# Optimization experiments

Hardware: AMD Instinct MI355X
Metric: run time of the kernel (lower is better)

The kernel has to match this reference:

```python
import jax
import jax.numpy as jnp
from jax import lax
import numpy as np


D_MODEL = 4096
BATCH = 1
SEQ = 8192
DEPTH = 1

CHUNK = 64
Q_BLOCK = 128
EPS = 1e-6
D_MIX = D_MODEL
LRU_WIDTH = D_MIX // 2
LRU_BLOCKS = 16
LRU_BLOCK_DIM = LRU_WIDTH // LRU_BLOCKS
CONV_WIDTH = 4
LRU_C = 8.0
MLA_HEADS = 16
QK_NOPE_DIM = 128
QK_ROPE_DIM = 64
QK_HEAD_DIM = QK_NOPE_DIM + QK_ROPE_DIM
V_HEAD_DIM = (D_MIX - LRU_WIDTH) // MLA_HEADS
Q_LORA_RANK = 1024
KV_LORA_RANK = 512
ROPE_THETA = 10000.0
D_FF = ((8 * D_MODEL // 3 + 255) // 256) * 256
IN_SPLITS = (LRU_WIDTH, LRU_WIDTH, Q_LORA_RANK, KV_LORA_RANK, QK_ROPE_DIM)
IN_COLS = sum(IN_SPLITS)
N_MOD = 6


def rms_norm(x, g):
    xf = x.astype(jnp.float32)
    y = xf * lax.rsqrt(jnp.mean(xf * xf, axis=-1, keepdims=True) + EPS)
    return (y * g.astype(jnp.float32)).astype(x.dtype)


def split_cols(t, sizes):
    offs = np.cumsum(sizes)[:-1].tolist()
    return jnp.split(t, offs, axis=-1)


def causal_depthwise_conv(x, w, b):
    S = x.shape[1]
    xp = jnp.pad(x, ((0, 0), (CONV_WIDTH - 1, 0), (0, 0)))
    y = b
    for k in range(CONV_WIDTH):
        y = y + xp[:, k:k + S, :] * w[k]
    return y


def block_diag_linear(x, w, b):
    B, S, _ = x.shape
    xb = x.reshape(B, S, LRU_BLOCKS, LRU_BLOCK_DIM)
    return jnp.einsum('bsni,nij->bsnj', xb, w).reshape(B, S, LRU_WIDTH) + b


def rg_lru(x, w_a, b_a, w_x, b_x, lam):
    r = jax.nn.sigmoid(block_diag_linear(x, w_a, b_a).astype(jnp.float32))
    i = jax.nn.sigmoid(block_diag_linear(x, w_x, b_x).astype(jnp.float32))
    log_a = -LRU_C * r * jax.nn.softplus(-lam.astype(jnp.float32))
    a = jnp.exp(log_a)
    u = jnp.sqrt(-jnp.expm1(2.0 * log_a)) * (i * x.astype(jnp.float32))

    def combine(left, right):
        a1, b1 = left
        a2, b2 = right
        return a1 * a2, a2 * b1 + b2

    _, h = lax.associative_scan(combine, (a, u), axis=1)
    return h.astype(x.dtype)


def rope_angles(positions):
    inv_freq = ROPE_THETA ** (-jnp.arange(0, QK_ROPE_DIM, 2, dtype=jnp.float32) / QK_ROPE_DIM)
    ang = positions.astype(jnp.float32)[..., None] * inv_freq
    return jnp.cos(ang), jnp.sin(ang)


def apply_rope(x, cos, sin):
    xf = x.astype(jnp.float32)
    x1, x2 = jnp.split(xf, 2, axis=-1)
    return jnp.concatenate([x1 * cos - x2 * sin, x2 * cos + x1 * sin], axis=-1).astype(x.dtype)


def mla(q_lat, kv_lat, k_rope, positions, g_q, w_q_up, g_kv, w_kv_up):
    B, S, _ = q_lat.shape
    q = jnp.dot(rms_norm(q_lat, g_q), w_q_up).reshape(B, S, MLA_HEADS, QK_HEAD_DIM)
    q_nope, q_pe = q[..., :QK_NOPE_DIM], q[..., QK_NOPE_DIM:]
    kv = jnp.dot(rms_norm(kv_lat, g_kv), w_kv_up).reshape(B, S, MLA_HEADS, QK_NOPE_DIM + V_HEAD_DIM)
    k_nope, v = kv[..., :QK_NOPE_DIM], kv[..., QK_NOPE_DIM:]
    cos, sin = rope_angles(positions)
    q_pe = apply_rope(q_pe, cos[:, :, None, :], sin[:, :, None, :])
    k_pe = apply_rope(k_rope, cos, sin)
    scale = QK_HEAD_DIM ** -0.5
    nqb = S // Q_BLOCK
    qn = q_nope.reshape(B, nqb, Q_BLOCK, MLA_HEADS, QK_NOPE_DIM).transpose(1, 0, 2, 3, 4)
    qp = q_pe.reshape(B, nqb, Q_BLOCK, MLA_HEADS, QK_ROPE_DIM).transpose(1, 0, 2, 3, 4)
    k_chunk = jnp.arange(S) // CHUNK

    def block(args):
        qb, qn_b, qp_b = args
        s = (jnp.einsum('bqhd,bkhd->bhqk', qn_b, k_nope)
             + jnp.einsum('bqhr,bkr->bhqk', qp_b, k_pe)).astype(jnp.float32) * scale
        q_chunk = (qb * Q_BLOCK + jnp.arange(Q_BLOCK)) // CHUNK
        mask = k_chunk[None, :] <= q_chunk[:, None]
        s = jnp.where(mask[None, None], s, -jnp.inf)
        p = jax.nn.softmax(s, axis=-1)
        return jnp.einsum('bhqk,bkhd->bqhd', p.astype(v.dtype), v)

    o = lax.map(block, (jnp.arange(nqb), qn, qp))
    return o.transpose(1, 0, 2, 3, 4).reshape(B, S, MLA_HEADS * V_HEAD_DIM)


def setup_inputs(seed: int = 0) -> dict:
    key = jax.random.key(seed)
    ks = jax.random.split(key, 32)

    def nrm(k, shape, scale):
        return jax.random.normal(k, shape, jnp.float32) * scale

    def gain(k, n):
        return 1.0 + 0.02 * jax.random.normal(k, (DEPTH, n), jnp.float32)

    x = jax.random.normal(ks[0], (BATCH, SEQ, D_MODEL), jnp.float32)
    c = jax.random.normal(ks[1], (BATCH, D_MODEL), jnp.float32)
    offset = jax.random.randint(ks[2], (BATCH, 1), 0, 4096, dtype=jnp.int32)
    positions = (offset + jnp.arange(SEQ, dtype=jnp.int32)[None, :]).astype(jnp.int32)
    u = jax.random.uniform(ks[3], (DEPTH, LRU_WIDTH), jnp.float32, minval=0.9, maxval=0.999)
    s = u ** (1.0 / LRU_C)
    lru_lambda = jnp.log(s) - jnp.log1p(-s)
    return {
        'x': x,
        'c': c,
        'positions': positions,
        'w_mod': nrm(ks[4], (DEPTH, D_MODEL, N_MOD * D_MODEL), 0.5 * D_MODEL ** -0.5),
        'b_mod': nrm(ks[5], (DEPTH, N_MOD * D_MODEL), 0.02),
        'g_pre_mix': gain(ks[6], D_MODEL),
        'w_in': nrm(ks[7], (DEPTH, D_MODEL, IN_COLS), D_MODEL ** -0.5),
        'conv_w': nrm(ks[8], (DEPTH, CONV_WIDTH, LRU_WIDTH), CONV_WIDTH ** -0.5),
        'conv_b': nrm(ks[9], (DEPTH, LRU_WIDTH), 0.02),
        'lru_w_a': nrm(ks[10], (DEPTH, LRU_BLOCKS, LRU_BLOCK_DIM, LRU_BLOCK_DIM), LRU_BLOCK_DIM ** -0.5),
        'lru_b_a': nrm(ks[11], (DEPTH, LRU_WIDTH), 0.02),
        'lru_w_x': nrm(ks[12], (DEPTH, LRU_BLOCKS, LRU_BLOCK_DIM, LRU_BLOCK_DIM), LRU_BLOCK_DIM ** -0.5),
        'lru_b_x': nrm(ks[13], (DEPTH, LRU_WIDTH), 0.02),
        'lru_lambda': lru_lambda,
        'g_q_lat': gain(ks[14], Q_LORA_RANK),
        'w_q_up': nrm(ks[15], (DEPTH, Q_LORA_RANK, MLA_HEADS * QK_HEAD_DIM), Q_LORA_RANK ** -0.5),
        'g_kv_lat': gain(ks[16], KV_LORA_RANK),
        'w_kv_up': nrm(ks[17], (DEPTH, KV_LORA_RANK, MLA_HEADS * (QK_NOPE_DIM + V_HEAD_DIM)), KV_LORA_RANK ** -0.5),
        'g_lru_out': gain(ks[18], LRU_WIDTH),
        'g_mla_out': gain(ks[19], MLA_HEADS * V_HEAD_DIM),
        'w_out': nrm(ks[20], (DEPTH, D_MIX, D_MODEL), D_MIX ** -0.5),
        'g_post_mix': gain(ks[21], D_MODEL),
        'g_pre_ffn': gain(ks[22], D_MODEL),
        'w_gate': nrm(ks[23], (DEPTH, D_MODEL, D_FF), D_MODEL ** -0.5),
        'w_up': nrm(ks[24], (DEPTH, D_MODEL, D_FF), D_MODEL ** -0.5),
        'w_down': nrm(ks[25], (DEPTH, D_FF, D_MODEL), D_FF ** -0.5),
        'g_post_ffn': gain(ks[26], D_MODEL),
    }


def reference(x, c, positions, w_mod, b_mod, g_pre_mix, w_in, conv_w, conv_b, lru_w_a, lru_b_a,
              lru_w_x, lru_b_x, lru_lambda, g_q_lat, w_q_up, g_kv_lat, w_kv_up, g_lru_out, g_mla_out,
              w_out, g_post_mix, g_pre_ffn, w_gate, w_up, w_down, g_post_ffn):
    for l in range(DEPTH):
        mod = jnp.dot(jax.nn.silu(c), w_mod[l]) + b_mod[l]
        sh_a, sc_a, gt_a, sh_f, sc_f, gt_f = [m[:, None, :] for m in jnp.split(mod, N_MOD, axis=-1)]

        h = rms_norm(x, g_pre_mix[l]) * (1.0 + sc_a) + sh_a
        proj = jnp.dot(h, w_in[l])
        xr, gr, q_lat, kv_lat, k_rope = split_cols(proj, IN_SPLITS)
        xr = causal_depthwise_conv(xr, conv_w[l], conv_b[l])
        y_lru = rg_lru(xr, lru_w_a[l], lru_b_a[l], lru_w_x[l], lru_b_x[l], lru_lambda[l]) * jax.nn.gelu(gr)
        y_mla = mla(q_lat, kv_lat, k_rope, positions, g_q_lat[l], w_q_up[l], g_kv_lat[l], w_kv_up[l])
        y = jnp.concatenate([rms_norm(y_lru, g_lru_out[l]), rms_norm(y_mla, g_mla_out[l])], axis=-1)
        y = jnp.dot(y, w_out[l])
        x = x + gt_a * rms_norm(y, g_post_mix[l])

        h = rms_norm(x, g_pre_ffn[l]) * (1.0 + sc_f) + sh_f
        f = jnp.dot(jax.nn.silu(jnp.dot(h, w_gate[l])) * jnp.dot(h, w_up[l]), w_down[l])
        x = x + gt_f * rms_norm(f, g_post_ffn[l])
    return x
```

## Files before the change

kernel.hip:

```cpp
#include <hip/hip_runtime.h>
#include <cstdio>
#include <cstdint>

#ifndef LAUNCH_LIST
#define LAUNCH_LIST {0, 12}
#endif

#define LAS __attribute__((address_space(3)))
#define GAS __attribute__((address_space(1)))
typedef unsigned short bf16_t;
typedef short bf16x8 __attribute__((ext_vector_type(8)));
typedef float f32x4 __attribute__((ext_vector_type(4)));
typedef float f32x2 __attribute__((ext_vector_type(2)));
typedef float f32x16 __attribute__((ext_vector_type(16)));
typedef unsigned u32x4 __attribute__((ext_vector_type(4)));
typedef unsigned u32x2 __attribute__((ext_vector_type(2)));
typedef short s16x4 __attribute__((ext_vector_type(4)));

constexpr int S_ = 8192, DM = 4096, NIN = 5696, NINP = 5888, LRUW = 2048, QL = 1024, KVL = 512, ROPE = 64;
constexpr int NH = 16, NOPE = 128, VD = 128, DFF = 11008, NGU = 2 * DFF, NMOD = 6 * DM;
constexpr int COL_GR = 2048, COL_QL = 4096, COL_KVL = 5120, COL_KR = 5632;
constexpr float EPS = 1e-6f;
constexpr float QSCALE = 0.07216878364870322f * 1.4426950408889634f;

// ... 188 lines not shown
                    u32x4 w1, w2; w1.x = cvt_pk_bf16(o1[0], o1[1]); w1.y = cvt_pk_bf16(o1[2], o1[3]); w1.z = cvt_pk_bf16(o1[4], o1[5]); w1.w = cvt_pk_bf16(o1[6], o1[7]);
                    w2.x = cvt_pk_bf16(o2[0], o2[1]); w2.y = cvt_pk_bf16(o2[2], o2[3]); w2.z = cvt_pk_bf16(o2[4], o2[5]); w2.w = cvt_pk_bf16(o2[6], o2[7]);
                    *(u32x4*)rowp = w1; *(u32x4*)(rowp + 32) = w2; }
        }
    }
};
struct EpiGU {
    bf16_t* H;
    __device__ __forceinline__ void operator()(const f32x4 (&acc)[2][2][4][2], const Unit& u, int wr, int wc, int fr, int fq) const {
        const int row0 = u.pm * BM + wr * 64 + fr, col0 = u.pn * HALF + wc * 32 + 8 * fq;
#pragma unroll
        for (int ai = 0; ai < 2; ++ai)
#pragma unroll
            for (int m = 0; m < 4; ++m) { bf16_t* rowp = H + (size_t)(row0 + ai * HALF + m * 16) * DFF + col0;
                float h[8];
#pragma unroll
                for (int n = 0; n < 2; ++n)
#pragma unroll
                    for (int e = 0; e < 4; ++e) { const float gv = acc[ai][0][m][n][e], uv = acc[ai][1][m][n][e]; h[4 * n + e] = gv * __builtin_amdgcn_rcpf(1.0f + __expf(-gv)) * uv; }
                u32x4 w; w.x = cvt_pk_bf16(h[0], h[1]); w.y = cvt_pk_bf16(h[2], h[3]); w.z = cvt_pk_bf16(h[4], h[5]); w.w = cvt_pk_bf16(h[6], h[7]);
                *(u32x4*)rowp = w; }
    }
};
}

constexpr size_t MiB = 1u << 20;
constexpr size_t WS_CTL = 0, CTL_ZERO_BYTES = 1 * MiB;
constexpr size_t WS_MODP = 1 * MiB;
constexpr size_t WS_MOD = 3 * MiB;
constexpr size_t WS_CS = 4 * MiB;
constexpr size_t WS_RSQ = 6 * MiB;
constexpr size_t WS_RSKV = 6 * MiB + 65536;
constexpr size_t WS_RS1 = 6 * MiB + 131072;
constexpr size_t WS_CA = 7 * MiB;
constexpr size_t WS_CH = 7 * MiB + 512 * 1024;
constexpr size_t WS_WIN = 8 * MiB;
constexpr size_t WS_WQ = 54 * MiB;
constexpr size_t WS_WKV = 60 * MiB;
constexpr size_t WS_WG = 64 * MiB;
constexpr size_t WS_WOUT = 66 * MiB;
constexpr size_t WS_WGU = 98 * MiB;
constexpr size_t WS_WDN = 270 * MiB;
constexpr size_t WS_XN = 356 * MiB;
constexpr size_t WS_PROJ = 420 * MiB;
constexpr size_t WS_XC = 512 * MiB;
constexpr size_t WS_QN = 544 * MiB;
constexpr size_t WS_QPE = 576 * MiB;
constexpr size_t WS_KT = 592 * MiB;
constexpr size_t WS_VT = 624 * MiB;
constexpr size_t WS_KPE = 656 * MiB;
constexpr size_t WS_HLOC = 658 * MiB;
constexpr size_t WS_PP = 690 * MiB;
constexpr size_t WS_Y = 722 * MiB;
constexpr size_t WS_YO = 786 * MiB;
constexpr size_t WS_H = 850 * MiB;
constexpr size_t WS_F = 1022 * MiB;
constexpr size_t WS_END = 1086 * MiB;
constexpr int CW_BAR = 4096;

constexpr int RING_OFF = 0, RING_BYTES = 131072;
constexpr int FILL_OFF = 131072;
constexpr int LDS_BYTES = 163840;
constexpr int LDSCTL_OFF = 135168;
constexpr int NWAVES = 8;

#define LDS_WAIT() asm volatile("s_waitcnt lgkmcnt(0)" ::: "memory")
#define VM_WAIT() asm volatile("s_waitcnt vmcnt(0)" ::: "memory")

#define XB_TMO      128
#define XB_XCNT(j)  (256  + 64 * (j))
#define XB_XSUB(j)  (1280 + 64 * (j))
#define XB_XGEN(j)  (2304 + 64 * (j))
#define XB_TOP      3328
#define XB_TOPGEN   3392
#define XCD_BAR_WORDS 3456
#define XB_SPIN_CAP (1u << 18)
__device__ __forceinline__ unsigned xb_ld(unsigned* p)              { return __hip_atomic_load(p, __ATOMIC_RELAXED, __HIP_MEMORY_SCOPE_AGENT); }
__device__ __forceinline__ unsigned xb_add(unsigned* p, unsigned v) { return __hip_atomic_fetch_add(p, v, __ATOMIC_RELAXED, __HIP_MEMORY_SCOPE_AGENT); }
__device__ __forceinline__ unsigned xb_xcc_id() { return (unsigned)__builtin_amdgcn_s_getreg((3 << 11) | 20) & 0xFu; }
#define XB_SPIN(cond, bar) do { unsigned _sp = 0; while (cond) { __builtin_amdgcn_s_sleep(1); \
    if ((++_sp & 255u) == 0u) { if (xb_ld(&(bar)[XB_TMO])) break; if (_sp > XB_SPIN_CAP) { atomicAdd(&(bar)[XB_TMO], 1u); break; } } } } while (0)
struct XcdBarrier { unsigned* bar; unsigned x; unsigned* st; };
__device__ __forceinline__ XcdBarrier xcd_barrier_post(unsigned* bar, unsigned* st) {
    XcdBarrier b; b.bar = bar; b.x = xb_xcc_id(); b.st = st;
    if (threadIdx.x == 0) (void)xb_add(&bar[XB_XCNT(b.x)], 1u);
    return b;
}
__device__ __forceinline__ void xcd_barrier_complete(unsigned* bar, unsigned x, unsigned& nloc, unsigned& nx) {
    const unsigned G = gridDim.x * gridDim.y * gridDim.z;
    unsigned sum, cnt, mine, sp = 0u;
    for (;;) {
        sum = 0u; cnt = 0u; mine = 0u;
#pragma unroll
        for (unsigned j = 0; j < 16; ++j) { const unsigned c = xb_ld(&bar[XB_XCNT(j)]); sum += c; cnt += (c > 0u) ? 1u : 0u; mine = (j == x) ? c : mine; }
        if (sum == G) break;
        __builtin_amdgcn_s_sleep(1);
        if ((++sp & 255u) == 0u) { if (xb_ld(&bar[XB_TMO])) break; if (sp > XB_SPIN_CAP) { atomicAdd(&bar[XB_TMO], 1u); break; } }
    }
    nloc = mine > 0u ? mine : 1u; nx = cnt > 0u ? cnt : 1u;
}
__device__ __forceinline__ void xcd_barrier(const XcdBarrier& b) {
    asm volatile("s_waitcnt vmcnt(0)" ::: "memory");
    __syncthreads();
    if (threadIdx.x == 0) {
        unsigned* bar = b.bar;
        __builtin_amdgcn_s_waitcnt(0);
        unsigned nloc = xb_ld(&b.st[0]), nx = xb_ld(&b.st[1]);
        if (nloc == 0u) { xcd_barrier_complete(bar, b.x, nloc, nx); __hip_atomic_store(&b.st[0], nloc, __ATOMIC_RELAXED, __HIP_MEMORY_SCOPE_AGENT); __hip_atomic_store(&b.st[1], nx, __ATOMIC_RELAXED, __HIP_MEMORY_SCOPE_AGENT); }
        const unsigned old = xb_add(&bar[XB_XSUB(b.x)], 1u);
        const unsigned gen = old / nloc;
        if (old + 1u == (gen + 1u) * nloc) {
            __builtin_amdgcn_fence(__ATOMIC_RELEASE, "agent");
            asm volatile("s_waitcnt vmcnt(0)" ::: "memory");
            const unsigned og = xb_add(&bar[XB_TOP], 1u);
            const unsigned tg = og / nx;
            if (og + 1u == (tg + 1u) * nx) xb_add(&bar[XB_TOPGEN], 1u);
            else XB_SPIN(xb_ld(&bar[XB_TOPGEN]) == tg, bar);
            __builtin_amdgcn_fence(__ATOMIC_ACQUIRE, "agent");
            xb_add(&bar[XB_XGEN(b.x)], 1u);
            asm volatile("s_waitcnt vmcnt(0)" ::: "memory");
        } else {
            XB_SPIN(xb_ld(&bar[XB_XGEN(b.x)]) == gen, bar);
            __builtin_amdgcn_fence(__ATOMIC_ACQUIRE, "agent");
            asm volatile("s_waitcnt vmcnt(0)" ::: "memory");
        }
    }
    __syncthreads();
}

struct Frame {
    LAS unsigned char* lds;
    int wave, vcu, G;
    float* out;
    unsigned char* ws;
};
#define WSP(T, off) ((T*)(F.ws + (off)))
__device__ __forceinline__ int lane_id() { return (int)__builtin_amdgcn_mbcnt_hi(~0u, __builtin_amdgcn_mbcnt_lo(~0u, 0u)); }
template <int OFF> __device__ __forceinline__ const float* arg_ptr() {
    unsigned long long p; const unsigned long long k = (unsigned long long)__builtin_amdgcn_kernarg_segment_ptr();
    asm volatile("s_load_dwordx2 %0, %1, %2\n\ts_waitcnt lgkmcnt(0)" : "=s"(p) : "s"(k), "i"(OFF));
    return (const float*)p;
}
#define INP(i) arg_ptr<8 * (i)>()

constexpr int WDN_KB_P0A = 56;
constexpr int WGU_KB_P0A = 46;
struct TrIt { const float* src; bf16_t* dst; const float* ks; int ldw, K; };
__device__ __forceinline__ void tr_load(const TrIt& t, f32x4 (&v)[8], int lane) {
    const int kr = lane >> 3, c4 = lane & 7;
#pragma unroll
    for (int i = 0; i < 8; ++i) v[i] = __builtin_nontemporal_load((const GAS f32x4*)(t.src + (size_t)(kr + 8 * i) * t.ldw + 4 * c4));
}
__device__ __forceinline__ void tr_put(const TrIt& t, f32x4 (&v)[8], LAS float* scr, int lane) {
    const int kr = lane >> 3, c4 = lane & 7;
    if (t.ks) {
#pragma unroll
        for (int i = 0; i < 8; ++i) v[i] *= t.ks[kr + 8 * i];
    }
#pragma unroll
    for (int i = 0; i < 8; ++i) { LAS float* d = scr + (kr + 8 * i) * 33 + 4 * c4; d[0] = v[i][0]; d[1] = v[i][1]; d[2] = v[i][2]; d[3] = v[i][3]; }
    LDS_WAIT(); asm volatile("" ::: "memory");
    const int c = lane & 7;
#pragma unroll
    for (int j = 0; j < 4; ++j) { const int n = (lane >> 3) + 8 * j; const LAS float* s = scr + (8 * c) * 33 + n;
        u32x4 o; o.x = cvt_pk_bf16(s[0 * 33], s[1 * 33]); o.y = cvt_pk_bf16(s[2 * 33], s[3 * 33]); o.z = cvt_pk_bf16(s[4 * 33], s[5 * 33]); o.w = cvt_pk_bf16(s[6 * 33], s[7 * 33]);
        *(GAS u32x4*)(t.dst + (size_t)n * t.K + 8 * c) = o; }
    LDS_WAIT(); asm volatile("" ::: "memory");
}
__device__ __forceinline__ TrIt tr_mk(const float* W, int ldw, int c0, bf16_t* WT, int K, int n0, int k0, const float* kscale) {
    TrIt t; t.src = W + (size_t)k0 * ldw + c0; t.dst = WT + (size_t)n0 * K + k0; t.ks = kscale ? kscale + k0 : nullptr; t.ldw = ldw; t.K = K; return t; }
__device__ __forceinline__ TrIt tr_plain(const float* W, int N, bf16_t* WT, int K, int r, int kb0 = 0) { const int nnb = N / 32, nb = r % nnb, kb = kb0 + r / nnb; return tr_mk(W, N, nb * 32, WT, K, nb * 32, kb * 64, nullptr); }
#define TR_RUN(DECODE, first, stride, count, scr) do { const int ln_ = lane_id(); f32x4 va_[8], vb_[8]; TrIt cur_, nxt_; int r_ = (first); \
        if (r_ < (count)) { { const int r = r_; cur_ = (DECODE); } tr_load(cur_, va_, ln_); } \
        for (; r_ < (count); r_ += (stride)) { const bool hn_ = r_ + (stride) < (count); \
            if (hn_) { { const int r = r_ + (stride); nxt_ = (DECODE); } tr_load(nxt_, vb_, ln_); } \
            tr_put(cur_, va_, (scr), ln_); \
            if (hn_) { cur_ = nxt_; _Pragma("unroll") for (int i_ = 0; i_ < 8; ++i_) va_[i_] = vb_[i_]; } } } while (0)
__device__ __forceinline__ TrIt wgu_item(const float* wg, const float* wu, bf16_t* WT, int r, int kb0) {
    const int nb = r % 688, kb = kb0 + r / 688, t = nb >> 3, q = nb & 7;
    return tr_mk((q < 4) ? wg : wu, DFF, t * 128 + (q & 3) * 32, WT, DM, nb * 32, kb * 64, nullptr); }
__device__ __forceinline__ TrIt p0a_decode(Frame& F, int r) {
    constexpr int I_WIN = (NIN / 32) * (DM / 64), I_WQ = 96 * (QL / 64), I_WKV = 128 * (KVL / 64), I_WGU = (NGU / 32) * WGU_KB_P0A;
    if (r < I_WIN) return tr_plain(INP(6), NIN, WSP(bf16_t, WS_WIN), DM, r);
    r -= I_WIN;
    if (r < I_WQ) { const int nb = r % 96, kb = r / 96; int src;
        if (nb < 64) src = (nb >> 2) * 192 + (nb & 3) * 32; else { const int q = nb - 64, T = q >> 3, half = (q >> 2) & 1, hh = q & 3; src = (4 * T + hh) * 192 + 128 + half * 32; }
        return tr_mk(INP(15), NH * 192, src, WSP(bf16_t, WS_WQ), QL, nb * 32, kb * 64, INP(14)); }
    r -= I_WQ;
    if (r < I_WKV) { const int nb = r % 128, kb = r / 128; return tr_mk(INP(17), NH * 256, nb * 32, WSP(bf16_t, WS_WKV), KVL, nb * 32, kb * 64, INP(16)); }
    r -= I_WKV;
    if (r < I_WGU) return wgu_item(INP(23), INP(24), WSP(bf16_t, WS_WGU), r, 0);
    r -= I_WGU;
    if (r < 128 * WDN_KB_P0A) return tr_plain(INP(25), DM, WSP(bf16_t, WS_WDN), DFF, r);
    r -= 128 * WDN_KB_P0A;
    { const int kb = r & 1, jb = (r >> 1) & 3, gate = (r >> 3) & 1, n = r >> 4;
      return tr_mk((gate ? INP(11) : INP(9)) + (size_t)n * 16384, 128, jb * 32, WSP(bf16_t, WS_WG) + (size_t)(n * 256 + gate * 128) * 128, 128, jb * 32, kb * 64, nullptr); }
}
__device__ __forceinline__ void p0a_prep(Frame& F) {
    LAS float* scr = (LAS float*)(F.lds + RING_OFF + F.wave * 16384);
    const int gw = F.vcu * NWAVES + F.wave, NGW = F.G * NWAVES;
    {
        const float* cvec = INP(1); const GAS f32x4* W4 = (const GAS f32x4*)INP(3); f32x4* MP = WSP(f32x4, WS_MODP);
        for (int task = gw; task < 96 * 16; task += NGW) {
            const int cg = task % 96, ks = task / 96;
            f32x4 acc = (f32x4){0.f, 0.f, 0.f, 0.f};
            const GAS f32x4* wp = W4 + (size_t)(ks * 256) * (NMOD / 4) + cg * 64 + lane_id();
#pragma unroll 8
            for (int k = 0; k < 256; ++k) { const float cv = cvec[ks * 256 + k]; const float sv = cv / (1.0f + __expf(-cv)); acc += __builtin_nontemporal_load(wp + (size_t)k * (NMOD / 4)) * sv; }
            MP[(size_t)ks * (NMOD / 4) + cg * 64 + lane_id()] = acc;
        }
    }
    {
        const int* pos = (const int*)INP(2); f32x2* CS = WSP(f32x2, WS_CS);
        for (int idx = gw * 64 + lane_id(); idx < S_ * 32; idx += NGW * 64) {
            const int t = idx >> 5, j = idx & 31;
            const float inv = (float)exp(-(double)j * (9.210340371976184 / 32.0));
            const float ang = (float)pos[t] * inv;
            const double rev = (double)ang * 0.15915494309189535; const double fr = rev - rint(rev);
            const float frf = (float)fr;
            CS[idx] = (f32x2){__builtin_amdgcn_cosf(frf), __builtin_amdgcn_sinf(frf)};
        }
    }
    constexpr int NITEMS = (NIN / 32) * (DM / 64) + 96 * (QL / 64) + 128 * (KVL / 64) + (NGU / 32) * WGU_KB_P0A + 128 * WDN_KB_P0A + 16 * 2 * 4 * 2;
    TR_RUN(p0a_decode(F, r), gw, NGW, NITEMS, scr);
}

__device__ __forceinline__ float mod_col(const float* MP, const float* bmod, int col) {
    float s = bmod[col];
#pragma unroll
    for (int ks = 0; ks < 16; ++ks) s += MP[(size_t)ks * NMOD + col];
    return s;
}
__device__ __forceinline__ void p0b_xn(Frame& F) {
    const float* MP = WSP(float, WS_MODP); const float* bmod = INP(4);
    LAS float* cA = (LAS float*)(F.lds + RING_OFF); LAS float* cB = cA + DM;
    for (int ch = (F.wave * 64 + lane_id()); ch < DM; ch += NWAVES * 64) { const float sh = mod_col(MP, bmod, ch), sc = mod_col(MP, bmod, DM + ch); cA[ch] = INP(5)[ch] * (1.0f + sc); cB[ch] = sh; }
    { float* MOD = WSP(float, WS_MOD); for (int i = blockIdx.x * (NWAVES * 64) + (F.wave * 64 + lane_id()); i < NMOD; i += F.G * NWAVES * 64) MOD[i] = mod_col(MP, bmod, i); }
    __syncthreads();
    const int gw = F.vcu * NWAVES + F.wave, NGW = F.G * NWAVES;
    for (int row = gw; row < S_; row += NGW) {
        const GAS f32x4* xr = (const GAS f32x4*)(INP(0) + (size_t)row * DM) + lane_id();
        f32x4 v[16]; float s = 0.f;
#pragma unroll
        for (int j = 0; j < 16; ++j) { v[j] = xr[64 * j]; s += (v[j][0] * v[j][0] + v[j][1] * v[j][1]) + (v[j][2] * v[j][2] + v[j][3] * v[j][3]); }
        const float rstd = 1.0f / sqrtf(wave_sum(s) * (1.0f / DM) + EPS);
        u32x2* o8 = (u32x2*)(WSP(bf16_t, WS_XN) + (size_t)row * DM) + lane_id();
#pragma unroll
        for (int j = 0; j < 16; ++j) { const f32x4 a = *(const LAS f32x4*)(cA + 4 * (lane_id() + 64 * j)), b = *(const LAS f32x4*)(cB + 4 * (lane_id() + 64 * j));
            const f32x4 h = v[j] * rstd * a + b; u32x2 w; w.x = cvt_pk_bf16(h[0], h[1]); w.y = cvt_pk_bf16(h[2], h[3]); o8[64 * j] = w; }
    }
    __syncthreads();
}

__device__ __forceinline__ void p2_thin(Frame& F) {
    const int gw = F.vcu * NWAVES + F.wave, NGW = F.G * NWAVES;
    const bf16_t* PROJ = WSP(bf16_t, WS_PROJ);
    for (int row = gw; row < S_; row += NGW) {
        const bf16_t* pr = PROJ + (size_t)row * NINP;
        { const u32x4* q = (const u32x4*)(pr + COL_QL) + 2 * lane_id(); float s = 0.f;
#pragma unroll
          for (int i = 0; i < 2; ++i) { const u32x4 w = q[i];
#pragma unroll
            for (int e = 0; e < 4; ++e) { const float a = bflo(w[e]), b = bfhi(w[e]); s += a * a + b * b; } }
          s = wave_sum(s); if (lane_id() == 0) WSP(float, WS_RSQ)[row] = 1.0f / sqrtf(s * (1.0f / QL) + EPS); }
        { const u32x4 w = ((const u32x4*)(pr + COL_KVL))[lane_id()]; float s = 0.f;
#pragma unroll
          for (int e = 0; e < 4; ++e) { const float a = bflo(w[e]), b = bfhi(w[e]); s += a * a + b * b; }
          s = wave_sum(s); if (lane_id() == 0) WSP(float, WS_RSKV)[row] = 1.0f / sqrtf(s * (1.0f / KVL) + EPS); }
        if (lane_id() < 32) { const float x1 = bf1(pr[COL_KR + lane_id()]), x2 = bf1(pr[COL_KR + 32 + lane_id()]); const f32x2 c = WSP(f32x2, WS_CS)[(size_t)row * 32 + lane_id()];
            bf16_t* kp = WSP(bf16_t, WS_KPE) + (size_t)(row >> 6) * 4096 + (row & 63) * 8; const int d = lane_id();
            kp[(d >> 3) * 512 + (d & 7)] = (bf16_t)(cvt_pk_bf16(x1 * c[0] - x2 * c[1], 0.f) & 0xffffu); kp[((32 + d) >> 3) * 512 + (d & 7)] = (bf16_t)(cvt_pk_bf16(x2 * c[0] + x1 * c[1], 0.f) & 0xffffu); }
    }
    const float* cw = INP(7); const float* cb = INP(8);
    for (int item = gw * 64 + lane_id(); item < (S_ / 16) * (LRUW / 8); item += NGW * 64) {
        const int t0 = (item >> 8) * 16, ch0 = (item & 255) * 8;
        const GAS bf16_t* xp = (const GAS bf16_t*)PROJ + (size_t)t0 * NINP + ch0;
        u32x4 xr[19];
#pragma unroll
        for (int i = 0; i < 19; ++i) xr[i] = (t0 - 3 + i >= 0) ? *(const GAS u32x4*)(xp + (ptrdiff_t)(i - 3) * NINP) : (u32x4){0u, 0u, 0u, 0u};
        f32x4 wq[4][2], bq[2];
#pragma unroll
        for (int k = 0; k < 4; ++k) { wq[k][0] = *(const f32x4*)(cw + k * LRUW + ch0); wq[k][1] = *(const f32x4*)(cw + k * LRUW + ch0 + 4); }
        bq[0] = *(const f32x4*)(cb + ch0); bq[1] = *(const f32x4*)(cb + ch0 + 4);
        GAS bf16_t* op = (GAS bf16_t*)WSP(bf16_t, WS_XC) + (size_t)t0 * LRUW + ch0;
#pragma unroll
        for (int i = 0; i < 16; ++i) { f32x4 a0 = bq[0], a1 = bq[1];
#pragma unroll
            for (int k = 0; k < 4; ++k) { const u32x4 w = xr[i + k];
                a0 += wq[k][0] * (f32x4){bflo(w[0]), bfhi(w[0]), bflo(w[1]), bfhi(w[1])}; a1 += wq[k][1] * (f32x4){bflo(w[2]), bfhi(w[2]), bflo(w[3]), bfhi(w[3])}; }
            u32x4 o; o.x = cvt_pk_bf16(a0[0], a0[1]); o.y = cvt_pk_bf16(a0[2], a0[3]); o.z = cvt_pk_bf16(a1[0], a1[1]); o.w = cvt_pk_bf16(a1[2], a1[3]);
            *(GAS u32x4*)(op + (size_t)i * LRUW) = o; }
    }
}

__device__ __forceinline__ int crow(int r, int hi) { return (r & 3) + 8 * (r >> 2) + 4 * hi; }
__device__ __forceinline__ void lru_task(Frame& F, int task) {
    const int lane = lane_id(), r32 = lane & 31, hi = lane >> 5;
// ... 150 lines not shown
                if (s == 4) {
#pragma unroll
                    for (int d = 0; d < 4; ++d) qpf[d] = *(const LAS bf16x8*)(qpl + d * 1024);
                }
                const bf16x8 qf = (s < 8) ? qr[s & 7] : qpf[s & 3];
                p0 = __builtin_amdgcn_mfma_f32_32x32x16_bf16(kf[s & 3][0], qf, p0, 0, 0, 0); p1 = __builtin_amdgcn_mfma_f32_32x32x16_bf16(kf[s & 3][1], qf, p1, 0, 0, 0);
                __builtin_amdgcn_sched_barrier(0);
                if (s + 4 < 12) KLD(s + 4);
                if (pre && (s & 1) == 1 && s < 10) ATT_DMA1(s >> 1, j + 1, (j + 1) & 1, vsl);
                __builtin_amdgcn_sched_barrier(0);
            }
#undef KLD
            float mx = fmaxf(p0[0], p1[0]);
#pragma unroll
            for (int r = 1; r < 16; ++r) mx = fmaxf(fmaxf(mx, p0[r]), p1[r]);
            { auto rr = __builtin_amdgcn_permlane32_swap(__float_as_uint(mx), __float_as_uint(mx), false, false); mx = fmaxf(__uint_as_float(rr[0]), __uint_as_float(rr[1])); }
            if (__any(mx - m_reg > 8.0f)) {
                const float mn = fmaxf(m_reg, mx); const float alpha = __builtin_amdgcn_exp2f(m_reg - mn); m_reg = mn; l_reg *= alpha;
                if (hi == 0) wsf[r32] = alpha; asm volatile("s_waitcnt lgkmcnt(0)" ::: "memory");
#pragma unroll
                for (int d = 0; d < 4; ++d)
#pragma unroll
                    for (int r = 0; r < 16; ++r) o[d][r] *= wsf[crow(r, hi)];
            }
            float ps = 0.f;
#pragma unroll
            for (int r = 0; r < 16; ++r) { p0[r] = __builtin_amdgcn_exp2f(p0[r] - m_reg); p1[r] = __builtin_amdgcn_exp2f(p1[r] - m_reg); ps += p0[r] + p1[r]; }
            { auto rr = __builtin_amdgcn_permlane32_swap(__float_as_uint(ps), __float_as_uint(ps), false, false); ps = __uint_as_float(rr[0]) + __uint_as_float(rr[1]); }
            l_reg += ps;
#define PK4(P, BASE, OUT) do { unsigned a0 = cvt_pk_bf16(P[BASE + 0], P[BASE + 1]), a1 = cvt_pk_bf16(P[BASE + 2], P[BASE + 3]);   \
    unsigned b0_ = cvt_pk_bf16(P[BASE + 4], P[BASE + 5]), b1_ = cvt_pk_bf16(P[BASE + 6], P[BASE + 7]);                              \
    auto r0 = __builtin_amdgcn_permlane32_swap(a0, b0_, false, false); auto r1 = __builtin_amdgcn_permlane32_swap(a1, b1_, false, false); \
    u32x4 w = {r0[0], r1[0], r0[1], r1[1]}; OUT = __builtin_bit_cast(bf16x8, w); } while (0)
            PK4(p0, 0, pa0); PK4(p0, 8, pa1); PK4(p1, 0, pa2); PK4(p1, 8, pa3);
#undef PK4
            if (!lag) pv_tile(o, vbase + vs_cur, pa0, pa1, pa2, pa3);
        }
        vs_prev = vs_cur; vs_cur = vs_next;
    }
    if (lag && NT - 1 < my_nt) pv_tile(o, vbase + vs_prev, pa0, pa1, pa2, pa3);
    if (hi == 0) wsf[32 + r32] = l_reg;
    asm volatile("s_waitcnt lgkmcnt(0)" ::: "memory");
    bf16_t* Yo = WSP(bf16_t, WS_Y) + (size_t)q0 * DM + LRUW + h * 128;
#pragma unroll
    for (int r = 0; r < 16; ++r) { const int orow = crow(r, hi); const float rl = __builtin_amdgcn_rcpf(wsf[32 + orow]);
#pragma unroll
        for (int d0 = 0; d0 < 4; ++d0) Yo[(size_t)orow * DM + d0 * 32 + r32] = (bf16_t)(cvt_pk_bf16(o[d0][r] * rl, 0.f) & 0xffffu); }
#undef ATT_DMA
#undef ATT_DMA1
}
__device__ __forceinline__ void attn_phase(Frame& F) {
    for (int uidx = F.vcu; uidx < 256; uidx += F.G) {
        const int h = uidx >> 4, s = uidx & 15;
        attn_unit(F, h, s);
        attn_unit(F, h, 31 - s);
    }
    asm volatile("s_waitcnt vmcnt(0) lgkmcnt(0)" ::: "memory"); __builtin_amdgcn_s_barrier();
}

__device__ __forceinline__ void p5_finalize(Frame& F) {
    LAS float* carry = (LAS float*)(F.lds + RING_OFF);
    const float* CA = WSP(float, WS_CA); const float* CH = WSP(float, WS_CH);
    const bf16_t* HL = WSP(bf16_t, WS_HLOC); const bf16_t* PPi = WSP(bf16_t, WS_PP); const bf16_t* PROJ = WSP(bf16_t, WS_PROJ);
    bf16_t* Y = WSP(bf16_t, WS_Y);
    const float* g_lru = INP(18); const float* g_mla = INP(19);
    for (int rb = F.vcu; rb < S_ / 32; rb += F.G) {
        const int chunk = rb >> 3;
        __syncthreads();
        { const int c4 = (F.wave * 64 + lane_id()) * 4; f32x4 st = (f32x4){0.f, 0.f, 0.f, 0.f};
          for (int c = 0; c < chunk; c += 8) {
              f32x4 a[8], hh[8];
#pragma unroll
              for (int i = 0; i < 8; ++i) { const int cc = (c + i < chunk) ? c + i : c; a[i] = *(const GAS f32x4*)((const GAS float*)CA + cc * LRUW + c4); hh[i] = *(const GAS f32x4*)((const GAS float*)CH + cc * LRUW + c4); }
#pragma unroll
              for (int i = 0; i < 8; ++i) if (c + i < chunk) st = a[i] * st + hh[i]; }
          *(LAS f32x4*)(carry + c4) = st; }
        __syncthreads();
        for (int rr = 0; rr < 4; rr += 2) {
            const int row0 = rb * 32 + F.wave * 4 + rr, ln = lane_id();
            u32x4 hl[2][4], pp[2][4], gr[2][4], ov[2][4];
#pragma unroll
            for (int q = 0; q < 2; ++q)
#pragma unroll
                for (int j = 0; j < 4; ++j) { const int c0 = 8 * (ln + 64 * j); const size_t row = (size_t)(row0 + q);
                    hl[q][j] = *(const GAS u32x4*)((const GAS bf16_t*)HL + row * LRUW + c0); pp[q][j] = *(const GAS u32x4*)((const GAS bf16_t*)PPi + row * LRUW + c0);
                    gr[q][j] = *(const GAS u32x4*)((const GAS bf16_t*)PROJ + row * NINP + COL_GR + c0); ov[q][j] = *(const GAS u32x4*)((const GAS bf16_t*)Y + row * DM + LRUW + c0); }
#pragma unroll
            for (int q = 0; q < 2; ++q) {
                const size_t row = (size_t)(row0 + q);
                float y[4][8]; float ss = 0.f, s2 = 0.f;
#pragma unroll
                for (int j = 0; j < 4; ++j) { const int c0 = 8 * (ln + 64 * j);
                    const f32x4 ca = *(const LAS f32x4*)(carry + c0), cb = *(const LAS f32x4*)(carry + c0 + 4);
#pragma unroll
                    for (int e = 0; e < 4; ++e) { const float c_lo = (e < 2) ? ca[2 * e] : cb[2 * e - 4], c_hi = (e < 2) ? ca[2 * e + 1] : cb[2 * e - 3];
                        const float h0 = bflo(hl[q][j][e]) + bflo(pp[q][j][e]) * c_lo, h1 = bfhi(hl[q][j][e]) + bfhi(pp[q][j][e]) * c_hi;
                        const float y0 = h0 * gelu_tanh(bflo(gr[q][j][e])), y1 = h1 * gelu_tanh(bfhi(gr[q][j][e]));
                        y[j][2 * e] = y0; y[j][2 * e + 1] = y1; ss += y0 * y0 + y1 * y1;
                        const float a = bflo(ov[q][j][e]), b = bfhi(ov[q][j][e]); s2 += a * a + b * b; } }
                const float rstd = 1.0f / sqrtf(wave_sum(ss) * (1.0f / LRUW) + EPS), rstd2 = 1.0f / sqrtf(wave_sum(s2) * (1.0f / LRUW) + EPS);
#pragma unroll
                for (int j = 0; j < 4; ++j) { const int c0 = 8 * (ln + 64 * j); const f32x4 g0 = *(const f32x4*)(g_lru + c0), g1 = *(const f32x4*)(g_lru + c0 + 4), m0 = *(const f32x4*)(g_mla + c0), m1 = *(const f32x4*)(g_mla + c0 + 4);
                    u32x4 w; w.x = cvt_pk_bf16(y[j][0] * rstd * g0[0], y[j][1] * rstd * g0[1]); w.y = cvt_pk_bf16(y[j][2] * rstd * g0[2], y[j][3] * rstd * g0[3]);
                    w.z = cvt_pk_bf16(y[j][4] * rstd * g1[0], y[j][5] * rstd * g1[1]); w.w = cvt_pk_bf16(y[j][6] * rstd * g1[2], y[j][7] * rstd * g1[3]);
                    *(GAS u32x4*)((GAS bf16_t*)Y + row * DM + c0) = w;
                    u32x4 v; v.x = cvt_pk_bf16(bflo(ov[q][j][0]) * rstd2 * m0[0], bfhi(ov[q][j][0]) * rstd2 * m0[1]); v.y = cvt_pk_bf16(bflo(ov[q][j][1]) * rstd2 * m0[2], bfhi(ov[q][j][1]) * rstd2 * m0[3]);
                    v.z = cvt_pk_bf16(bflo(ov[q][j][2]) * rstd2 * m1[0], bfhi(ov[q][j][2]) * rstd2 * m1[1]); v.w = cvt_pk_bf16(bflo(ov[q][j][3]) * rstd2 * m1[2], bfhi(ov[q][j][3]) * rstd2 * m1[3]);
                    *(GAS u32x4*)((GAS bf16_t*)Y + row * DM + LRUW + c0) = v; }
            }
        }
    }
    __syncthreads();
}

__device__ __forceinline__ void p7_mid(Frame& F) {
    const float* MOD = WSP(float, WS_MOD);
    LAS float* cC = (LAS float*)(F.lds + RING_OFF); LAS float* cD = cC + DM; LAS float* cE = cD + DM;
    for (int ch = (F.wave * 64 + lane_id()); ch < DM; ch += NWAVES * 64) { cC[ch] = MOD[2 * DM + ch] * INP(21)[ch]; cD[ch] = INP(22)[ch] * (1.0f + MOD[4 * DM + ch]); cE[ch] = MOD[3 * DM + ch]; }
    __syncthreads();
    const int gw = F.vcu * NWAVES + F.wave, NGW = F.G * NWAVES;
    const bf16_t* YO = WSP(bf16_t, WS_YO); const float* xin = INP(0);
    for (int row = gw; row < S_; row += NGW) {
        u32x4 yv[8]; float s = 0.f;
#pragma unroll
        for (int j = 0; j < 8; ++j) { yv[j] = *(const u32x4*)(YO + (size_t)row * DM + 8 * (lane_id() + 64 * j));
#pragma unroll
            for (int e = 0; e < 4; ++e) { const float a = bflo(yv[j][e]), b = bfhi(yv[j][e]); s += a * a + b * b; } }
        const float rstd1 = 1.0f / sqrtf(wave_sum(s) * (1.0f / DM) + EPS);
        if (lane_id() == 0) WSP(float, WS_RS1)[row] = rstd1;
        f32x4 x1[8][2]; float s2 = 0.f;
#pragma unroll
        for (int j = 0; j < 8; ++j) { const int c0 = 8 * (lane_id() + 64 * j);
            const f32x4 xa = __builtin_nontemporal_load((const GAS f32x4*)(xin + (size_t)row * DM + c0)), xb = __builtin_nontemporal_load((const GAS f32x4*)(xin + (size_t)row * DM + c0 + 4));
            const f32x4 ca = *(const LAS f32x4*)(cC + c0), cb = *(const LAS f32x4*)(cC + c0 + 4);
            const f32x4 ya = (f32x4){bflo(yv[j][0]), bfhi(yv[j][0]), bflo(yv[j][1]), bfhi(yv[j][1])}, yb = (f32x4){bflo(yv[j][2]), bfhi(yv[j][2]), bflo(yv[j][3]), bfhi(yv[j][3])};
            const f32x4 a = xa + ca * ya * rstd1, b = xb + cb * yb * rstd1;
            x1[j][0] = a; x1[j][1] = b;
            s2 += (a[0] * a[0] + a[1] * a[1]) + (a[2] * a[2] + a[3] * a[3]) + (b[0] * b[0] + b[1] * b[1]) + (b[2] * b[2] + b[3] * b[3]); }
        const float rstd2 = 1.0f / sqrtf(wave_sum(s2) * (1.0f / DM) + EPS);
#pragma unroll
        for (int j = 0; j < 8; ++j) { const int c0 = 8 * (lane_id() + 64 * j);
            const f32x4 da = *(const LAS f32x4*)(cD + c0), db = *(const LAS f32x4*)(cD + c0 + 4), ea = *(const LAS f32x4*)(cE + c0), eb = *(const LAS f32x4*)(cE + c0 + 4);
            const f32x4 ha = x1[j][0] * rstd2 * da + ea, hb = x1[j][1] * rstd2 * db + eb;
            u32x4 w; w.x = cvt_pk_bf16(ha[0], ha[1]); w.y = cvt_pk_bf16(ha[2], ha[3]); w.z = cvt_pk_bf16(hb[0], hb[1]); w.w = cvt_pk_bf16(hb[2], hb[3]);
            *(u32x4*)(WSP(bf16_t, WS_XN) + (size_t)row * DM + c0) = w; }
    }
    __syncthreads();
}

__device__ __forceinline__ void p10_final(Frame& F) {
    const float* MOD = WSP(float, WS_MOD);
    LAS float* cF = (LAS float*)(F.lds + RING_OFF); LAS float* cC = cF + DM;
    for (int ch = (F.wave * 64 + lane_id()); ch < DM; ch += NWAVES * 64) { cF[ch] = MOD[5 * DM + ch] * INP(26)[ch]; cC[ch] = MOD[2 * DM + ch] * INP(21)[ch]; }
    __syncthreads();
    const int gw = F.vcu * NWAVES + F.wave, NGW = F.G * NWAVES;
    const GAS bf16_t* FB = (const GAS bf16_t*)WSP(bf16_t, WS_F); const GAS bf16_t* YO = (const GAS bf16_t*)WSP(bf16_t, WS_YO); const GAS float* X = (const GAS float*)INP(0);
    for (int row = gw; row < S_; row += NGW) {
        u32x4 fv[8]; float s = 0.f;
#pragma unroll
        for (int j = 0; j < 8; ++j) { fv[j] = *(const GAS u32x4*)(FB + (size_t)row * DM + 8 * (lane_id() + 64 * j));
#pragma unroll
            for (int e = 0; e < 4; ++e) { const float a = bflo(fv[j][e]), b = bfhi(fv[j][e]); s += a * a + b * b; } }
        const float rstd = 1.0f / sqrtf(wave_sum(s) * (1.0f / DM) + EPS);
        const float rstd1 = WSP(float, WS_RS1)[row];
#pragma unroll
        for (int j = 0; j < 8; ++j) { const int c0 = 8 * (lane_id() + 64 * j);
            const f32x4 xa = __builtin_nontemporal_load((const GAS f32x4*)(X + (size_t)row * DM + c0)), xb = __builtin_nontemporal_load((const GAS f32x4*)(X + (size_t)row * DM + c0 + 4));
            const f32x4 ca = *(const LAS f32x4*)(cF + c0), cb = *(const LAS f32x4*)(cF + c0 + 4), da = *(const LAS f32x4*)(cC + c0), db = *(const LAS f32x4*)(cC + c0 + 4);
            const f32x4 fa = (f32x4){bflo(fv[j][0]), bfhi(fv[j][0]), bflo(fv[j][1]), bfhi(fv[j][1])}, fb = (f32x4){bflo(fv[j][2]), bfhi(fv[j][2]), bflo(fv[j][3]), bfhi(fv[j][3])};
            const u32x4 yw = *(const GAS u32x4*)(YO + (size_t)row * DM + c0);
            const f32x4 ya = (f32x4){bflo(yw[0]), bfhi(yw[0]), bflo(yw[1]), bfhi(yw[1])}, yb = (f32x4){bflo(yw[2]), bfhi(yw[2]), bflo(yw[3]), bfhi(yw[3])};
            const f32x4 x1a = xa + da * ya * rstd1, x1b = xb + db * yb * rstd1;
            GAS float* op = (GAS float*)F.out + (size_t)row * DM + c0;
            __builtin_nontemporal_store(x1a + ca * fa * rstd, (GAS f32x4*)op); __builtin_nontemporal_store(x1b + cb * fb * rstd, (GAS f32x4*)(op + 4));
            if ((j & 3) == 3) __builtin_amdgcn_sched_barrier(0); }
    }
}

constexpr int NPH = 12;
struct Args { const float* in[27]; float* out; unsigned char* ws; int ph_lo, ph_hi, li, pad; };

template <class Epi, bool ALIGN>
__device__ __forceinline__ void run_gemm(Frame& F, const pg8::Gemm& g, const Epi& E) {
    pg8::StaticOrder S; S.init(g.M, g.N, F.G, (int)blockIdx.x);
    pg8::gemm_phase<Epi, pg8::StaticOrder, ALIGN>(F.lds + RING_OFF, g, S, E);
}

__global__ void __launch_bounds__(NWAVES * 64, 2) mk_fwd(Args args) {
    extern __shared__ __attribute__((aligned(16))) unsigned char lds_raw[];
    Frame F;
    F.lds = (LAS unsigned char*)lds_raw;
    F.wave = __builtin_amdgcn_readfirstlane((int)threadIdx.x >> 6);
    F.G = gridDim.x; { const int bx = blockIdx.x; F.vcu = (F.G % 8 == 0) ? (bx % 8) * (F.G / 8) + bx / 8 : bx; }
    F.out = args.out; F.ws = args.ws;
    unsigned* bar_region = (unsigned*)(F.ws + WS_CTL) + CW_BAR + args.li * 4096;
    XcdBarrier bar = xcd_barrier_post(bar_region, bar_region + XCD_BAR_WORDS + 2 * blockIdx.x);
#define GRID_BAR() xcd_barrier(bar)
    const int lo = args.ph_lo, hi = args.ph_hi;
#define IN(k) (lo <= (k) && (k) < hi)
#define BOTH(k) (IN(k) && IN((k) + 1))

    if (IN(0)) { p0a_prep(F); if (BOTH(0)) GRID_BAR(); }
    if (IN(1)) { p0b_xn(F); if (BOTH(1)) GRID_BAR(); }
    if (IN(2)) {
        pg8::Gemm g{WSP(bf16_t, WS_XN), WSP(bf16_t, WS_WIN), S_, NINP, DM, DM, DM};
        pg8::EpiStore E{WSP(bf16_t, WS_PROJ), NINP};
        run_gemm<pg8::EpiStore, true>(F, g, E);
        const int first = ((S_ / 256) * (NINP / 256)) % F.G;
        if ((int)blockIdx.x >= first) { LAS float* scr = (LAS float*)(F.lds + RING_OFF + F.wave * 16384); const int lw = ((int)blockIdx.x - first) * NWAVES + F.wave, nlw = (F.G - first) * NWAVES;
            const float* wsrc = INP(20); TR_RUN(tr_plain(wsrc, DM, WSP(bf16_t, WS_WOUT), DM, r), lw, nlw, 128 * (DM / 64), scr); }
        if (BOTH(2)) GRID_BAR();
    }
    if (IN(3)) { p2_thin(F); if (BOTH(3)) GRID_BAR(); }
    if (IN(4)) {
        { pg8::Gemm g{WSP(bf16_t, WS_PROJ) + COL_QL, WSP(bf16_t, WS_WQ), S_, NH * 192, QL, NINP, QL};
          pg8::EpiQ E{WSP(bf16_t, WS_QN), WSP(bf16_t, WS_QPE), WSP(float, WS_RSQ), WSP(f32x2, WS_CS)};
          run_gemm<pg8::EpiQ, true>(F, g, E);
          const int first = ((S_ / 256) * (NH * 192 / 256)) % F.G;
          if (first > 0 && (int)blockIdx.x >= first) { LAS float* scr = (LAS float*)(F.lds + RING_OFF + F.wave * 16384); const int lw = ((int)blockIdx.x - first) * NWAVES + F.wave, nlw = (F.G - first) * NWAVES;
              const float* wg = INP(23); const float* wu = INP(24); TR_RUN(wgu_item(wg, wu, WSP(bf16_t, WS_WGU), r, WGU_KB_P0A), lw, nlw, 688 * (64 - WGU_KB_P0A), scr); }
          else if (first == 0) { LAS float* scr = (LAS float*)(F.lds + RING_OFF + F.wave * 16384); const float* wg = INP(23); const float* wu = INP(24);
              TR_RUN(wgu_item(wg, wu, WSP(bf16_t, WS_WGU), r, WGU_KB_P0A), F.vcu * NWAVES + F.wave, F.G * NWAVES, 688 * (64 - WGU_KB_P0A), scr); }
          __syncthreads(); }
        { pg8::Gemm g{WSP(bf16_t, WS_PROJ) + COL_KVL, WSP(bf16_t, WS_WKV), S_, NH * 256, KVL, NINP, KVL};
          pg8::EpiKV E{WSP(bf16_t, WS_KT), WSP(bf16_t, WS_VT), WSP(float, WS_RSKV)};
// ... 64 lines not shown
```

Before: 3.048 ms.

## Store residual as bf16, reduce mod partials in LDS, use nontemporal loads

The mixer-residual phase now stores the intermediate residual x1 as bf16 into a reused workspace region. The final phase reads that instead of reloading fp32 x, the YO output and the per-row rstd, which cuts traffic in the last phase but adds a bf16 rounding of the residual stream. The modulation GEMV now reduces its partial sums across waves in LDS, so mod_col sums 2 partials instead of 16. The change also moves more w_down transpose work into phase 0a, reorders the attention causal unit pairs so the heavier one runs first, and switches several streaming loads to nontemporal.

```diff
diff --git a/kernel.hip b/kernel.hip
--- a/kernel.hip
+++ b/kernel.hip
@@ -264,6 +264,7 @@
 constexpr size_t WS_HLOC = 658 * MiB;
 constexpr size_t WS_PP = 690 * MiB;
 constexpr size_t WS_Y = 722 * MiB;
+constexpr size_t WS_X1B = 722 * MiB;
 constexpr size_t WS_YO = 786 * MiB;
 constexpr size_t WS_H = 850 * MiB;
 constexpr size_t WS_F = 1022 * MiB;
@@ -355,7 +356,7 @@
 }
 #define INP(i) arg_ptr<8 * (i)>()
 
-constexpr int WDN_KB_P0A = 56;
+constexpr int WDN_KB_P0A = 64;
 constexpr int WGU_KB_P0A = 46;
 struct TrIt { const float* src; bf16_t* dst; const float* ks; int ldw, K; };
 __device__ __forceinline__ void tr_load(const TrIt& t, f32x4 (&v)[8], int lane) {
@@ -412,14 +413,21 @@
     LAS float* scr = (LAS float*)(F.lds + RING_OFF + F.wave * 16384);
     const int gw = F.vcu * NWAVES + F.wave, NGW = F.G * NWAVES;
     {
-        const float* cvec = INP(1); const GAS f32x4* W4 = (const GAS f32x4*)INP(3); f32x4* MP = WSP(f32x4, WS_MODP);
-        for (int task = gw; task < 96 * 16; task += NGW) {
-            const int cg = task % 96, ks = task / 96;
+        const float* cvec = INP(1); const GAS f32x4* W4 = (const GAS f32x4*)INP(3);
+        LAS float* red = (LAS float*)(F.lds + FILL_OFF);
+        for (int v = F.vcu; v < 192; v += F.G) {
+            const int cg = v % 96, kh = v / 96, ks = kh * 8 + F.wave;
             f32x4 acc = (f32x4){0.f, 0.f, 0.f, 0.f};
             const GAS f32x4* wp = W4 + (size_t)(ks * 256) * (NMOD / 4) + cg * 64 + lane_id();
 #pragma unroll 8
             for (int k = 0; k < 256; ++k) { const float cv = cvec[ks * 256 + k]; const float sv = cv / (1.0f + __expf(-cv)); acc += __builtin_nontemporal_load(wp + (size_t)k * (NMOD / 4)) * sv; }
-            MP[(size_t)ks * (NMOD / 4) + cg * 64 + lane_id()] = acc;
+            *(LAS f32x4*)(red + F.wave * 256 + 4 * lane_id()) = acc;
+            __syncthreads();
+            if (F.wave < 4) { const int col = F.wave * 64 + lane_id(); float t = 0.f;
+#pragma unroll
+                for (int w = 0; w < 8; ++w) t += red[w * 256 + col];
+                WSP(float, WS_MODP)[(size_t)kh * NMOD + cg * 256 + col] = t; }
+            __syncthreads();
         }
     }
     {
@@ -440,7 +448,7 @@
 __device__ __forceinline__ float mod_col(const float* MP, const float* bmod, int col) {
     float s = bmod[col];
 #pragma unroll
-    for (int ks = 0; ks < 16; ++ks) s += MP[(size_t)ks * NMOD + col];
+    for (int ks = 0; ks < 2; ++ks) s += MP[(size_t)ks * NMOD + col];
     return s;
 }
 __device__ __forceinline__ void p0b_xn(Frame& F) {
@@ -454,7 +462,7 @@
         const GAS f32x4* xr = (const GAS f32x4*)(INP(0) + (size_t)row * DM) + lane_id();
         f32x4 v[16]; float s = 0.f;
 #pragma unroll
-        for (int j = 0; j < 16; ++j) { v[j] = xr[64 * j]; s += (v[j][0] * v[j][0] + v[j][1] * v[j][1]) + (v[j][2] * v[j][2] + v[j][3] * v[j][3]); }
+        for (int j = 0; j < 16; ++j) { v[j] = __builtin_nontemporal_load(xr + 64 * j); s += (v[j][0] * v[j][0] + v[j][1] * v[j][1]) + (v[j][2] * v[j][2] + v[j][3] * v[j][3]); }
         const float rstd = 1.0f / sqrtf(wave_sum(s) * (1.0f / DM) + EPS);
         u32x2* o8 = (u32x2*)(WSP(bf16_t, WS_XN) + (size_t)row * DM) + lane_id();
 #pragma unroll
@@ -711,8 +719,8 @@
 __device__ __forceinline__ void attn_phase(Frame& F) {
     for (int uidx = F.vcu; uidx < 256; uidx += F.G) {
         const int h = uidx >> 4, s = uidx & 15;
+        attn_unit(F, h, 31 - s);
         attn_unit(F, h, s);
-        attn_unit(F, h, 31 - s);
     }
     asm volatile("s_waitcnt vmcnt(0) lgkmcnt(0)" ::: "memory"); __builtin_amdgcn_s_barrier();
 }
@@ -742,8 +750,8 @@
             for (int q = 0; q < 2; ++q)
 #pragma unroll
                 for (int j = 0; j < 4; ++j) { const int c0 = 8 * (ln + 64 * j); const size_t row = (size_t)(row0 + q);
-                    hl[q][j] = *(const GAS u32x4*)((const GAS bf16_t*)HL + row * LRUW + c0); pp[q][j] = *(const GAS u32x4*)((const GAS bf16_t*)PPi + row * LRUW + c0);
-                    gr[q][j] = *(const GAS u32x4*)((const GAS bf16_t*)PROJ + row * NINP + COL_GR + c0); ov[q][j] = *(const GAS u32x4*)((const GAS bf16_t*)Y + row * DM + LRUW + c0); }
+                    hl[q][j] = __builtin_nontemporal_load((const GAS u32x4*)((const GAS bf16_t*)HL + row * LRUW + c0)); pp[q][j] = __builtin_nontemporal_load((const GAS u32x4*)((const GAS bf16_t*)PPi + row * LRUW + c0));
+                    gr[q][j] = __builtin_nontemporal_load((const GAS u32x4*)((const GAS bf16_t*)PROJ + row * NINP + COL_GR + c0)); ov[q][j] = __builtin_nontemporal_load((const GAS u32x4*)((const GAS bf16_t*)Y + row * DM + LRUW + c0)); }
 #pragma unroll
             for (int q = 0; q < 2; ++q) {
                 const size_t row = (size_t)(row0 + q);
@@ -782,7 +790,7 @@
     for (int row = gw; row < S_; row += NGW) {
         u32x4 yv[8]; float s = 0.f;
 #pragma unroll
-        for (int j = 0; j < 8; ++j) { yv[j] = *(const u32x4*)(YO + (size_t)row * DM + 8 * (lane_id() + 64 * j));
+        for (int j = 0; j < 8; ++j) { yv[j] = __builtin_nontemporal_load((const GAS u32x4*)((const GAS bf16_t*)YO + (size_t)row * DM + 8 * (lane_id() + 64 * j)));
 #pragma unroll
             for (int e = 0; e < 4; ++e) { const float a = bflo(yv[j][e]), b = bfhi(yv[j][e]); s += a * a + b * b; } }
         const float rstd1 = 1.0f / sqrtf(wave_sum(s) * (1.0f / DM) + EPS);
@@ -801,6 +809,7 @@
         for (int j = 0; j < 8; ++j) { const int c0 = 8 * (lane_id() + 64 * j);
             const f32x4 da = *(const LAS f32x4*)(cD + c0), db = *(const LAS f32x4*)(cD + c0 + 4), ea = *(const LAS f32x4*)(cE + c0), eb = *(const LAS f32x4*)(cE + c0 + 4);
             const f32x4 ha = x1[j][0] * rstd2 * da + ea, hb = x1[j][1] * rstd2 * db + eb;
+            { const f32x4 a = x1[j][0], b = x1[j][1]; u32x4 w1; w1.x = cvt_pk_bf16(a[0], a[1]); w1.y = cvt_pk_bf16(a[2], a[3]); w1.z = cvt_pk_bf16(b[0], b[1]); w1.w = cvt_pk_bf16(b[2], b[3]); *(u32x4*)(WSP(bf16_t, WS_X1B) + (size_t)row * DM + c0) = w1; }
             u32x4 w; w.x = cvt_pk_bf16(ha[0], ha[1]); w.y = cvt_pk_bf16(ha[2], ha[3]); w.z = cvt_pk_bf16(hb[0], hb[1]); w.w = cvt_pk_bf16(hb[2], hb[3]);
             *(u32x4*)(WSP(bf16_t, WS_XN) + (size_t)row * DM + c0) = w; }
     }
@@ -809,27 +818,26 @@
 
 __device__ __forceinline__ void p10_final(Frame& F) {
     const float* MOD = WSP(float, WS_MOD);
-    LAS float* cF = (LAS float*)(F.lds + RING_OFF); LAS float* cC = cF + DM;
-    for (int ch = (F.wave * 64 + lane_id()); ch < DM; ch += NWAVES * 64) { cF[ch] = MOD[5 * DM + ch] * INP(26)[ch]; cC[ch] = MOD[2 * DM + ch] * INP(21)[ch]; }
+    LAS float* cF = (LAS float*)(F.lds + RING_OFF);
+    for (int ch = (F.wave * 64 + lane_id()); ch < DM; ch += NWAVES * 64) cF[ch] = MOD[5 * DM + ch] * INP(26)[ch];
     __syncthreads();
     const int gw = F.vcu * NWAVES + F.wave, NGW = F.G * NWAVES;
-    const GAS bf16_t* FB = (const GAS bf16_t*)WSP(bf16_t, WS_F); const GAS bf16_t* YO = (const GAS bf16_t*)WSP(bf16_t, WS_YO); const GAS float* X = (const GAS float*)INP(0);
+    const GAS bf16_t* FB = (const GAS bf16_t*)WSP(bf16_t, WS_F); const GAS bf16_t* X1 = (const GAS bf16_t*)WSP(bf16_t, WS_X1B);
     for (int row = gw; row < S_; row += NGW) {
         u32x4 fv[8]; float s = 0.f;
 #pragma unroll
-        for (int j = 0; j < 8; ++j) { fv[j] = *(const GAS u32x4*)(FB + (size_t)row * DM + 8 * (lane_id() + 64 * j));
+        for (int j = 0; j < 8; ++j) { fv[j] = __builtin_nontemporal_load((const GAS u32x4*)(FB + (size_t)row * DM + 8 * (lane_id() + 64 * j))); }
+#pragma unroll
+        for (int j = 0; j < 8; ++j) {
 #pragma unroll
             for (int e = 0; e < 4; ++e) { const float a = bflo(fv[j][e]), b = bfhi(fv[j][e]); s += a * a + b * b; } }
         const float rstd = 1.0f / sqrtf(wave_sum(s) * (1.0f / DM) + EPS);
-        const float rstd1 = WSP(float, WS_RS1)[row];
 #pragma unroll
         for (int j = 0; j < 8; ++j) { const int c0 = 8 * (lane_id() + 64 * j);
-            const f32x4 xa = __builtin_nontemporal_load((const GAS f32x4*)(X + (size_t)row * DM + c0)), xb = __builtin_nontemporal_load((const GAS f32x4*)(X + (size_t)row * DM + c0 + 4));
-            const f32x4 ca = *(const LAS f32x4*)(cF + c0), cb = *(const LAS f32x4*)(cF + c0 + 4), da = *(const LAS f32x4*)(cC + c0), db = *(const LAS f32x4*)(cC + c0 + 4);
+            const f32x4 ca = *(const LAS f32x4*)(cF + c0), cb = *(const LAS f32x4*)(cF + c0 + 4);
             const f32x4 fa = (f32x4){bflo(fv[j][0]), bfhi(fv[j][0]), bflo(fv[j][1]), bfhi(fv[j][1])}, fb = (f32x4){bflo(fv[j][2]), bfhi(fv[j][2]), bflo(fv[j][3]), bfhi(fv[j][3])};
-            const u32x4 yw = *(const GAS u32x4*)(YO + (size_t)row * DM + c0);
-            const f32x4 ya = (f32x4){bflo(yw[0]), bfhi(yw[0]), bflo(yw[1]), bfhi(yw[1])}, yb = (f32x4){bflo(yw[2]), bfhi(yw[2]), bflo(yw[3]), bfhi(yw[3])};
-            const f32x4 x1a = xa + da * ya * rstd1, x1b = xb + db * yb * rstd1;
+            const u32x4 xw = __builtin_nontemporal_load((const GAS u32x4*)(X1 + (size_t)row * DM + c0));
+            const f32x4 x1a = (f32x4){bflo(xw[0]), bfhi(xw[0]), bflo(xw[1]), bfhi(xw[1])}, x1b = (f32x4){bflo(xw[2]), bfhi(xw[2]), bflo(xw[3]), bfhi(xw[3])};
             GAS float* op = (GAS float*)F.out + (size_t)row * DM + c0;
             __builtin_nontemporal_store(x1a + ca * fa * rstd, (GAS f32x4*)op); __builtin_nontemporal_store(x1b + cb * fb * rstd, (GAS f32x4*)(op + 4));
             if ((j & 3) == 3) __builtin_amdgcn_sched_barrier(0); }
```

After: 3.008 ms, median of 2. No clear change (-1.3%).
